# Kernel optimization log

Measured on AMD Instinct MI355X. Metric: run time of the kernel, lower is better.

The kernel has to match this reference:

```python
"""Hybrid bidirectional encoder layer (Griffin-style parallel branches with learned sigmoid gates).

Inputs:
  x   : (BATCH, SEQ, D_MODEL) float32 residual stream
  mem : (BATCH, MEM_TOKENS, D_MODEL) float32 fixed memory tokens
  per-layer parameters stacked on a leading DEPTH axis.
Output:
  (BATCH, SEQ, D_MODEL)

Per layer:
  h = RMSNorm(x)
  one combined input projection of h -> [attn q | attn k | attn v | gMLP z | memory q | 3 branch gates]
  branch A: GQA self-attention (QK-norm, 2-D axial rotary over the 64-wide token grid), bidirectional,
            swept in 128-query blocks
  branch B: chunked gMLP spatial gating, u * (W_s RMSNorm(v) + b) with a full 128x128 position-mixing
            matrix per channel group inside each 128-token chunk
  branch C: cross-attention (QK-norm) into the memory tokens
  each branch -> D_MODEL via its own projection, gated by sigmoid(h W_gate_b), summed, one output projection
  x = x + merged
  x = x + SquaredReLU-MLP(RMSNorm(x))
"""
import jax, jax.numpy as jnp
from jax import lax
import numpy as np

D_MODEL = 2048
BATCH = 1
SEQ = 8192
DEPTH = 1

HEAD_DIM = 128
N_Q_HEADS = 8
N_KV_HEADS = 2
Q_PER_KV = N_Q_HEADS // N_KV_HEADS
Q_BLOCK = 128
GRID_W = 64
ROPE_THETA = 10000.0
ROPE_PAIRS = HEAD_DIM // 4
GMLP_GROUPS = 4
GMLP_GROUP_DIM = 128
GMLP_WIDTH = GMLP_GROUPS * GMLP_GROUP_DIM
CHUNK = 128
MEM_TOKENS = 256
N_MEM_HEADS = 4
MEM_WIDTH = N_MEM_HEADS * HEAD_DIM
N_BRANCHES = 3
D_FF = 4 * D_MODEL
EPS = 1e-6

ATTN_Q_W = N_Q_HEADS * HEAD_DIM
ATTN_KV_W = N_KV_HEADS * HEAD_DIM
SPLITS = [ATTN_Q_W, ATTN_KV_W, ATTN_KV_W, 2 * GMLP_WIDTH, MEM_WIDTH, N_BRANCHES * D_MODEL]
IN_W = sum(SPLITS)
SPLIT_IDX = list(np.cumsum(SPLITS)[:-1].tolist())


def rms_norm(x, g):
    xf = x.astype(jnp.float32)
    y = xf * lax.rsqrt(jnp.mean(xf * xf, axis=-1, keepdims=True) + EPS)
    return (y * g.astype(jnp.float32)).astype(x.dtype)


def axial_rope_tables(S, dtype):
    rows = S // GRID_W
    t_row = jnp.repeat(jnp.arange(rows), GRID_W).astype(jnp.float32)
    t_col = jnp.tile(jnp.arange(GRID_W), rows).astype(jnp.float32)
    inv = ROPE_THETA ** (-jnp.arange(ROPE_PAIRS, dtype=jnp.float32) / ROPE_PAIRS)
    ar = t_row[:, None] * inv
    ac = t_col[:, None] * inv
    ang = jnp.concatenate([ar, ar, ac, ac], axis=-1)
    return jnp.cos(ang).astype(dtype), jnp.sin(ang).astype(dtype)


def apply_axial_rope(x, cos, sin):
    xs = x.reshape(*x.shape[:-1], 2, 2, ROPE_PAIRS)
    rot = jnp.stack([-xs[..., 1, :], xs[..., 0, :]], axis=-2).reshape(x.shape)
    return x * cos[None, :, None, :] + rot * sin[None, :, None, :]


def self_attention(q, k, v):
    B, S = q.shape[0], q.shape[1]
    nb = S // Q_BLOCK
    q = q * jnp.asarray(HEAD_DIM ** -0.5, q.dtype)
    qb = q.reshape(B, nb, Q_BLOCK, N_KV_HEADS, Q_PER_KV, HEAD_DIM).transpose(1, 0, 2, 3, 4, 5)

    def block(qblk):
        s = jnp.einsum('bqgrd,bkgd->bgrqk', qblk, k).astype(jnp.float32)
        p = jax.nn.softmax(s, axis=-1).astype(v.dtype)
        return jnp.einsum('bgrqk,bkgd->bqgrd', p, v)

    o = lax.map(block, qb)
    return o.transpose(1, 0, 2, 3, 4, 5).reshape(B, S, N_Q_HEADS * HEAD_DIM)


def chunked_gmlp(z, sgu_g, w_s, b_s):
    B, S = z.shape[0], z.shape[1]
    u, v = jnp.split(z, 2, axis=-1)
    v = rms_norm(v, sgu_g)
    vc = v.reshape(B, S // CHUNK, CHUNK, GMLP_GROUPS, GMLP_GROUP_DIM)
    mixed = jnp.einsum('gij,bcjgd->bcigd', w_s, vc) + b_s.T[None, None, :, :, None]
    return u * mixed.reshape(B, S, GMLP_WIDTH)


def memory_attention(qm, mem_n, w_mem_kv, mq_g, mk_g):
    B, S = qm.shape[0], qm.shape[1]
    M = mem_n.shape[1]
    km, vm = jnp.split(mem_n @ w_mem_kv, 2, axis=-1)
    qm = rms_norm(qm.reshape(B, S, N_MEM_HEADS, HEAD_DIM), mq_g) * jnp.asarray(HEAD_DIM ** -0.5, qm.dtype)
    km = rms_norm(km.reshape(B, M, N_MEM_HEADS, HEAD_DIM), mk_g)
    vm = vm.reshape(B, M, N_MEM_HEADS, HEAD_DIM)
    s = jnp.einsum('bshd,bmhd->bhsm', qm, km).astype(jnp.float32)
    p = jax.nn.softmax(s, axis=-1).astype(vm.dtype)
    return jnp.einsum('bhsm,bmhd->bshd', p, vm).reshape(B, S, MEM_WIDTH)


def setup_inputs(seed: int = 0) -> dict:
    key = jax.random.key(seed)
    ks = jax.random.split(key, 24)
    f32 = jnp.float32

    def w(k, shape, fan_in, scale=1.0):
        return jax.random.normal(k, shape, f32) * (scale * fan_in ** -0.5)

    def gain(k, shape):
        return 1.0 + 0.02 * jax.random.normal(k, shape, f32)

    L = DEPTH
    return {
        "x": jax.random.normal(ks[0], (BATCH, SEQ, D_MODEL), f32),
        "mem": jax.random.normal(ks[1], (BATCH, MEM_TOKENS, D_MODEL), f32),
        "norm_mix": gain(ks[2], (L, D_MODEL)),
        "w_in": w(ks[3], (L, D_MODEL, IN_W), D_MODEL),
        "q_norm": gain(ks[4], (L, HEAD_DIM)),
        "k_norm": gain(ks[5], (L, HEAD_DIM)),
        "sgu_norm": gain(ks[6], (L, GMLP_WIDTH)),
        "w_spatial": w(ks[7], (L, GMLP_GROUPS, CHUNK, CHUNK), CHUNK),
        "b_spatial": 1.0 + 0.02 * jax.random.normal(ks[8], (L, GMLP_GROUPS, CHUNK), f32),
        "mem_norm": gain(ks[9], (L, D_MODEL)),
        "w_mem_kv": w(ks[10], (L, D_MODEL, 2 * MEM_WIDTH), D_MODEL),
        "mq_norm": gain(ks[11], (L, HEAD_DIM)),
        "mk_norm": gain(ks[12], (L, HEAD_DIM)),
        "w_attn_o": w(ks[13], (L, ATTN_Q_W, D_MODEL), ATTN_Q_W),
        "w_gmlp_o": w(ks[14], (L, GMLP_WIDTH, D_MODEL), GMLP_WIDTH),
        "w_mem_o": w(ks[15], (L, MEM_WIDTH, D_MODEL), MEM_WIDTH),
        "w_out": w(ks[16], (L, D_MODEL, D_MODEL), D_MODEL, 0.5),
        "norm_ffn": gain(ks[17], (L, D_MODEL)),
        "w_ffn_up": w(ks[18], (L, D_MODEL, D_FF), D_MODEL),
        "w_ffn_down": w(ks[19], (L, D_FF, D_MODEL), D_FF, 0.5),
    }


def reference(x, mem, norm_mix, w_in, q_norm, k_norm, sgu_norm, w_spatial, b_spatial,
              mem_norm, w_mem_kv, mq_norm, mk_norm, w_attn_o, w_gmlp_o, w_mem_o, w_out,
              norm_ffn, w_ffn_up, w_ffn_down):
    B, S = x.shape[0], x.shape[1]
    cos, sin = axial_rope_tables(S, x.dtype)
    for l in range(DEPTH):
        h = rms_norm(x, norm_mix[l])
        proj = h @ w_in[l]
        q, k, v, zg, qm, gate_logits = jnp.split(proj, SPLIT_IDX, axis=-1)

        q = apply_axial_rope(rms_norm(q.reshape(B, S, N_Q_HEADS, HEAD_DIM), q_norm[l]), cos, sin)
        k = apply_axial_rope(rms_norm(k.reshape(B, S, N_KV_HEADS, HEAD_DIM), k_norm[l]), cos, sin)
        v = v.reshape(B, S, N_KV_HEADS, HEAD_DIM)
        y_attn = self_attention(q, k, v) @ w_attn_o[l]

        y_gmlp = chunked_gmlp(jax.nn.gelu(zg), sgu_norm[l], w_spatial[l], b_spatial[l]) @ w_gmlp_o[l]

        mem_n = rms_norm(mem, mem_norm[l])
        y_mem = memory_attention(qm, mem_n, w_mem_kv[l], mq_norm[l], mk_norm[l]) @ w_mem_o[l]

        g_a, g_g, g_m = jnp.split(jax.nn.sigmoid(gate_logits), N_BRANCHES, axis=-1)
        merged = g_a * y_attn + g_g * y_gmlp + g_m * y_mem
        x = x + merged @ w_out[l]

        h2 = rms_norm(x, norm_ffn[l])
        x = x + jnp.square(jax.nn.relu(h2 @ w_ffn_up[l])) @ w_ffn_down[l]
    return x
```

## Files before the change

kernel.hip:

```cpp
#include <hip/hip_runtime.h>
#include <hip/hip_cooperative_groups.h>
#include <cstdio>
#include <cstdint>
namespace cg = cooperative_groups;

#define LAS __attribute__((address_space(3)))
typedef unsigned short bf16_t;
typedef short bf16x8 __attribute__((ext_vector_type(8)));
typedef short s16x4 __attribute__((ext_vector_type(4)));
typedef float f32x4 __attribute__((ext_vector_type(4)));
typedef float f32x8 __attribute__((ext_vector_type(8)));
typedef float f32x16 __attribute__((ext_vector_type(16)));
typedef unsigned u32x4 __attribute__((ext_vector_type(4)));
typedef unsigned u32x2 __attribute__((ext_vector_type(2)));

constexpr int S = 8192, DM = 2048, INW = 9216, DFF = 8192, MEMT = 256;
constexpr float EPS = 1e-6f;
constexpr size_t MiB = 1024ull * 1024ull;
constexpr size_t WS_WDOWN = 0 * MiB, WS_WUP = 32 * MiB, WS_WOUT = 64 * MiB, WS_WCAT = 72 * MiB, WS_H = 80 * MiB  ,
                 WS_SMALL = 112 * MiB, WS_R0 = 116 * MiB  , WS_WMKV = 152 * MiB, WS_GATES = 156 * MiB,
                 WS_QMRAW = 252 * MiB, WS_VB = 268 * MiB, WS_UB = 272 * MiB, WS_END = 280 * MiB;
constexpr size_t SM_ROWSS = 0, SM_SSV = 32 * 1024, SM_MEMN = 64 * 1024, SM_KMRAW = SM_MEMN + 1 * MiB, SM_KMB = SM_KMRAW + 512 * 1024, SM_VMB = SM_KMB + 256 * 1024, SM_BAR = 2560 * 1024  , SM_CS = SM_BAR + 64 * 1024  , SM_SSQ = 3072 * 1024  ,
                 SM_ROWSSP = 3584 * 1024  , SM_SSVP = 3840 * 1024  ;
constexpr size_t R0_QB = 0  , R0_KB = 24 * MiB, R0_VN = 28 * MiB;
// ... 232 lines not shown
                    if (!isqm && wc == 0 && fq == 0) SSVP[(size_t)t * 2 + (pn - 8)] = tot[ai][m][0] + tot[ai][m][1]; }
            return;
        }
        int mode, ld, c0; bf16_t* base;
        if (pn == 5)      { base = Vb;    ld = 256;  c0 = 0; mode = 0; }
        else if (pn < 8)  { base = Ub;    ld = 512;  c0 = (pn - 6) * 256; mode = 1; }
        else              { base = GATES; ld = 6144; c0 = (pn - 12) * 256; mode = 2; }
#pragma unroll
        for (int ai = 0; ai < 2; ++ai)
#pragma unroll
            for (int m = 0; m < 4; ++m) { const size_t roff = (size_t)(row0 + ai * HALF + m * 16) * ld + c0 + cl;
#pragma unroll
                for (int bj = 0; bj < 2; ++bj) { f32x4 v0 = acc[ai][bj][m][0], v1 = acc[ai][bj][m][1];
                    if (mode == 1) {
#pragma unroll
                        for (int j = 0; j < 4; ++j) { v0[j] = gelu_tanh(v0[j]); v1[j] = gelu_tanh(v1[j]); } }
                    else if (mode == 2) {
#pragma unroll
                        for (int j = 0; j < 4; ++j) { v0[j] = sigmoidf_(v0[j]); v1[j] = sigmoidf_(v1[j]); } }
                    *(u32x4*)(base + roff + bj * HALF) = pack8(v0, v1); } }
    }
};
struct EpiMemKV {
    LAS float* xch;
    __device__ __forceinline__ void operator()(const f32x4 (&acc)[2][2][4][2], const Unit& u, int wr, int wc, int fr, int fq) const {
        CArgs* ap = ARGP(); unsigned char* ws = ap->ws; bf16_t* KMb = (bf16_t*)(ws + WS_SMALL + SM_KMB); bf16_t* VMb = (bf16_t*)(ws + WS_SMALL + SM_VMB); const float* mk_norm = ap->mk_norm;
        const int pn = u.pn; const int row0 = u.pm * BM + wr * 64 + fr, cl = wc * 32 + 8 * fq;
        float tot[2][4][2];
        if (pn < 2) head_ss_exchange(acc, xch, wr, wc, fr, fq, tot);
        const f32x4 g0 = *(const f32x4*)(mk_norm + cl), g1 = *(const f32x4*)(mk_norm + cl + 4);
#pragma unroll
        for (int ai = 0; ai < 2; ++ai)
#pragma unroll
            for (int m = 0; m < 4; ++m) { const size_t roff = (size_t)(pn & 1) * 65536 + (size_t)(row0 + ai * HALF + m * 16) * 256 + cl;
#pragma unroll
                for (int bj = 0; bj < 2; ++bj) { f32x4 v0 = acc[ai][bj][m][0], v1 = acc[ai][bj][m][1];
                    if (pn < 2) { const float r = __builtin_amdgcn_rsqf(tot[ai][m][bj] * (1.f / 128.f) + EPS); v0 = v0 * r * g0; v1 = v1 * r * g1; *(u32x4*)(KMb + roff + bj * HALF) = pack8(v0, v1); }
                    else { *(u32x4*)(VMb + roff + bj * HALF) = pack8(v0, v1); } } }
    }
};
__device__ __forceinline__ void unpack8(const u32x4 w, f32x4& lo, f32x4& hi) {
    lo[0] = __uint_as_float(w.x << 16); lo[1] = __uint_as_float(w.x & 0xffff0000u); lo[2] = __uint_as_float(w.y << 16); lo[3] = __uint_as_float(w.y & 0xffff0000u);
    hi[0] = __uint_as_float(w.z << 16); hi[1] = __uint_as_float(w.z & 0xffff0000u); hi[2] = __uint_as_float(w.w << 16); hi[3] = __uint_as_float(w.w & 0xffff0000u);
}
struct EpiBranch {
    __device__ __forceinline__ void operator()(f32x4 (&acc)[2][2][4][2], const Unit& u, int wr, int wc, int fr, int fq) const {
        unsigned char* ws = ARGP()->ws; const bf16_t* GATES = (const bf16_t*)(ws + WS_GATES); bf16_t* MERGED = (bf16_t*)(ws + WS_R0);
        const int br = u.tag; const int row0 = u.pm * BM + wr * 64 + fr, col0 = u.pn * BM + wc * 32 + 8 * fq;
        const bf16_t* gp = GATES + (size_t)row0 * 6144 + br * 2048 + col0;
#pragma unroll
        for (int ai = 0; ai < 2; ++ai) {
            u32x4 ga[4][2], gb[4][2];
#pragma unroll
            for (int m = 0; m < 4; ++m)
#pragma unroll
                for (int bj = 0; bj < 2; ++bj) { const bf16_t* p = gp + (size_t)(ai * HALF + m * 16) * 6144 + bj * HALF;
                    ga[m][bj] = *(const u32x4*)p; if (br < 2) gb[m][bj] = *(const u32x4*)(p + 2048); }
#pragma unroll
            for (int m = 0; m < 4; ++m)
#pragma unroll
                for (int bj = 0; bj < 2; ++bj) { f32x4 g0, g1; unpack8(ga[m][bj], g0, g1);
                    if (br < 2) { f32x4 h0, h1; unpack8(gb[m][bj], h0, h1);
#pragma unroll
                        for (int j = 0; j < 4; ++j) { g0[j] *= __builtin_amdgcn_rcpf(h0[j]); g1[j] *= __builtin_amdgcn_rcpf(h1[j]); }
                        acc[ai][bj][m][0] *= g0; acc[ai][bj][m][1] *= g1; }
                    else { *(u32x4*)(MERGED + (size_t)(row0 + ai * HALF + m * 16) * DM + col0 + bj * HALF) = pack8(acc[ai][bj][m][0] * g0, acc[ai][bj][m][1] * g1); } }
        }
    }
};
struct ResidInit {
    int which;
    __device__ __forceinline__ void operator()(f32x4 (&acc)[2][2][4][2], const Unit& u, int wr, int wc, int fr, int fq) const {
        CArgs* ap = ARGP(); const float* R = which ? (const float*)ap->out : ap->x;
        const int row0 = u.pm * BM + wr * 64 + fr, col0 = u.pn * BM + wc * 32 + 8 * fq;
#pragma unroll
        for (int ai = 0; ai < 2; ++ai)
#pragma unroll
            for (int m = 0; m < 4; ++m)
#pragma unroll
                for (int bj = 0; bj < 2; ++bj) { const float* p = R + (size_t)(row0 + ai * HALF + m * 16) * DM + col0 + bj * HALF; acc[ai][bj][m][0] = *(const f32x4*)p; acc[ai][bj][m][1] = *(const f32x4*)(p + 4); }
    }
};
struct EpiOut {
    LAS float* xch; f32x4 g[2][2];
    int gpn;
    __device__ __forceinline__ void operator()(const f32x4 (&acc)[2][2][4][2], const Unit& u, int wr, int wc, int fr, int fq) const {
        CArgs* ap = ARGP(); unsigned char* ws = ap->ws; const float* G = ap->norm_ffn; float* X1 = ap->out; bf16_t* A2 = (bf16_t*)(ws + WS_H); float* ROWSSP = (float*)(ws + WS_SMALL + SM_ROWSSP);
        float tot[2][4][2];
        head_ss_exchange(acc, xch, wr, wc, fr, fq, tot);
        const int row0 = u.pm * BM + wr * 64 + fr, col0 = u.pn * BM + wc * 32 + 8 * fq;
        f32x4 gl[2][2];
        if (u.pn == gpn) {
#pragma unroll
            for (int bj = 0; bj < 2; ++bj) { gl[bj][0] = g[bj][0]; gl[bj][1] = g[bj][1]; }
        } else {
#pragma unroll
            for (int bj = 0; bj < 2; ++bj) { gl[bj][0] = *(const f32x4*)(G + col0 + bj * HALF); gl[bj][1] = *(const f32x4*)(G + col0 + bj * HALF + 4); }
        }
#pragma unroll
        for (int ai = 0; ai < 2; ++ai)
#pragma unroll
            for (int m = 0; m < 4; ++m) { const int row = row0 + ai * HALF + m * 16;
#pragma unroll
                for (int bj = 0; bj < 2; ++bj) { const size_t off = (size_t)row * DM + col0 + bj * HALF;
                    const f32x4 v0 = acc[ai][bj][m][0], v1 = acc[ai][bj][m][1];
                    *(f32x4*)(X1 + off) = v0; *(f32x4*)(X1 + off + 4) = v1;
                    *(u32x4*)(A2 + off) = pack8(v0 * gl[bj][0], v1 * gl[bj][1]); }
                if (wc == 0 && fq == 0) ROWSSP[(size_t)row * 8 + u.pn] = tot[ai][m][0] + tot[ai][m][1]; }
    }
};
struct EpiUp {
    int pm0; float rs0[2][4];
    __device__ static __forceinline__ void load_rs(const float* ROWSSP, int row0, float (&rs)[2][4]) {
        float rsv[2][4];
#pragma unroll
        for (int ai = 0; ai < 2; ++ai)
#pragma unroll
            for (int m = 0; m < 4; ++m) { const float* pp = ROWSSP + (size_t)(row0 + ai * HALF + m * 16) * 8; const f32x4 pa = *(const f32x4*)pp, pb = *(const f32x4*)(pp + 4);
                rsv[ai][m] = ((pa[0] + pa[1]) + (pa[2] + pa[3])) + ((pb[0] + pb[1]) + (pb[2] + pb[3])); }
#pragma unroll
        for (int ai = 0; ai < 2; ++ai)
#pragma unroll
            for (int m = 0; m < 4; ++m) rs[ai][m] = __builtin_amdgcn_rsqf(rsv[ai][m] * (1.0f / DM) + EPS);
    }
    __device__ __forceinline__ void operator()(const f32x4 (&acc)[2][2][4][2], const Unit& u, int wr, int wc, int fr, int fq) const {
        unsigned char* ws = ARGP()->ws; const float* ROWSSP = (const float*)(ws + WS_SMALL + SM_ROWSSP); bf16_t* U2 = (bf16_t*)(ws + WS_R0);
        const int row0 = u.pm * BM + wr * 64 + fr, col0 = u.pn * BM + wc * 32 + 8 * fq;
        float rs[2][4];
        if (u.pm == pm0) {
#pragma unroll
            for (int ai = 0; ai < 2; ++ai)
#pragma unroll
                for (int m = 0; m < 4; ++m) rs[ai][m] = rs0[ai][m];
        } else load_rs(ROWSSP, row0, rs);
#pragma unroll
        for (int ai = 0; ai < 2; ++ai)
#pragma unroll
            for (int m = 0; m < 4; ++m) { const int row = row0 + ai * HALF + m * 16;
#pragma unroll
                for (int bj = 0; bj < 2; ++bj) { f32x4 v0 = acc[ai][bj][m][0] * rs[ai][m], v1 = acc[ai][bj][m][1] * rs[ai][m];
#pragma unroll
                    for (int j = 0; j < 4; ++j) { const float a = fmaxf(v0[j], 0.f), b = fmaxf(v1[j], 0.f); v0[j] = a * a; v1[j] = b * b; }
                    *(u32x4*)(U2 + (size_t)row * DFF + col0 + bj * HALF) = pack8(v0, v1); } }
    }
};
struct EpiDown {
    __device__ __forceinline__ void operator()(const f32x4 (&acc)[2][2][4][2], const Unit& u, int wr, int wc, int fr, int fq) const {
        float* OUT = ARGP()->out;
        const int row0 = u.pm * BM + wr * 64 + fr, col0 = u.pn * BM + wc * 32 + 8 * fq;
#pragma unroll
        for (int ai = 0; ai < 2; ++ai)
#pragma unroll
            for (int m = 0; m < 4; ++m)
#pragma unroll
                for (int bj = 0; bj < 2; ++bj) { float* p = OUT + (size_t)(row0 + ai * HALF + m * 16) * DM + col0 + bj * HALF; *(f32x4*)p = acc[ai][bj][m][0]; *(f32x4*)(p + 4) = acc[ai][bj][m][1]; }
    }
};
}

namespace att {
constexpr int D = 128, NW = 8, QBLK = 32, KVBLK = 64;
constexpr float SCALE = 0.088388347648318440f;
constexpr float THR = 8.f;
constexpr size_t SHM_V = KVBLK * D * 2, SHM_K = KVBLK * D * 2, SHM_ATTN = 2 * SHM_V + 2 * SHM_K + NW * 64 * 4;
#define KSWZ(row, colB) ((row) * 256 + ((colB) ^ (((row) & 7) << 4)))
#define SBAR() __builtin_amdgcn_sched_barrier(0)
__device__ __forceinline__ int crow(int r, int hi) { return (r & 3) + 8 * (r >> 2) + 4 * hi; }
__device__ __forceinline__ void partialSM(f32x16& p0, f32x16& p1, float& m_reg, float& mn, float& alpha) {
  constexpr float C = SCALE * 1.4426950408889634f;
  float pmax = p0[0];
#pragma unroll
  for (int r = 1; r < 16; ++r) pmax = fmaxf(pmax, p0[r]);
#pragma unroll
  for (int r = 0; r < 16; ++r) pmax = fmaxf(pmax, p1[r]);
  { auto rr = __builtin_amdgcn_permlane32_swap(__float_as_uint(pmax), __float_as_uint(pmax), false, false);
    pmax = fmaxf(__uint_as_float(rr[0]), __uint_as_float(rr[1])); }
  if (__builtin_expect(__all(pmax - m_reg <= THR / SCALE), 1)) { mn = m_reg; alpha = 1.f; }
  else { mn = fmaxf(m_reg, pmax); alpha = __builtin_amdgcn_exp2f((m_reg - mn) * C); m_reg = mn; }
  float mnC = -mn * C;
#pragma unroll
  for (int r = 0; r < 16; ++r) p0[r] = fmaf(p0[r], C, mnC);
#pragma unroll
  for (int r = 0; r < 16; ++r) p1[r] = fmaf(p1[r], C, mnC);
#pragma unroll
  for (int r = 0; r < 16; ++r) p0[r] = __builtin_amdgcn_exp2f(p0[r]);
}
__device__ __forceinline__ void finishSM(f32x16& p0, f32x16& p1, float alpha, float& l_reg, bf16x8& pa0, bf16x8& pa1, bf16x8& pa2, bf16x8& pa3) {
#pragma unroll
  for (int r = 0; r < 16; ++r) p1[r] = __builtin_amdgcn_exp2f(p1[r]);
  float ps = 0;
#pragma unroll
  for (int r = 0; r < 16; ++r) ps += p0[r];
#pragma unroll
  for (int r = 0; r < 16; ++r) ps += p1[r];
  { auto rr = __builtin_amdgcn_permlane32_swap(__float_as_uint(ps), __float_as_uint(ps), false, false);
    ps = __uint_as_float(rr[0]) + __uint_as_float(rr[1]); }
  l_reg = l_reg * alpha + ps;
#define PK4(P, BASE, OUT) do { unsigned a0 = cvt_pk_bf16(P[BASE + 0], P[BASE + 1]), a1 = cvt_pk_bf16(P[BASE + 2], P[BASE + 3]);   \
    unsigned b0 = cvt_pk_bf16(P[BASE + 4], P[BASE + 5]), b1 = cvt_pk_bf16(P[BASE + 6], P[BASE + 7]);                              \
    auto r0 = __builtin_amdgcn_permlane32_swap(a0, b0, false, false); auto r1 = __builtin_amdgcn_permlane32_swap(a1, b1, false, false); \
    u32x4 w = {r0[0], r1[0], r0[1], r1[1]}; OUT = *reinterpret_cast<bf16x8*>(&w); } while (0)
  PK4(p0, 0, pa0); PK4(p0, 8, pa1); PK4(p1, 0, pa2); PK4(p1, 8, pa3);
#undef PK4
}
__device__ __forceinline__ void qkt(f32x16& p0, f32x16& p1, const bf16_t* Ks, const bf16x8* qr, int r32, int hi) {
  p0 = f32x16{}; p1 = f32x16{};
#pragma unroll
  for (int d0 = 0; d0 < 8; ++d0) { int cb = (d0 * 16 + hi * 8) * 2;
    bf16x8 b0 = *reinterpret_cast<const bf16x8*>((const char*)Ks + KSWZ(r32, cb));
    bf16x8 b1 = *reinterpret_cast<const bf16x8*>((const char*)Ks + KSWZ(32 + r32, cb));
    p0 = __builtin_amdgcn_mfma_f32_32x32x16_bf16(b0, qr[d0], p0, 0, 0, 0);
    p1 = __builtin_amdgcn_mfma_f32_32x32x16_bf16(b1, qr[d0], p1, 0, 0, 0); }
}
__device__ __forceinline__ int v_st(int k, int c) { const int kk = (k & ~0xC) | ((k & 4) << 1) | ((k & 8) >> 1); return ((kk >> 3) * 4 + (c >> 5)) * 512 + ((kk & 7) * 32 + (c & 31)) * 2; }
__device__ __forceinline__ int v_rd_base(int lane) { return ((lane & 3) << 3) | (((lane >> 2) & 3) << 6) | (((lane >> 4) & 1) << 5) | (((lane >> 5) & 1) << 8); }
constexpr int v_rd_off(int d0, int ks, int half) { return d0 * 512 + ks * 4096 + half * 2048; }
template <int OFF> __device__ __forceinline__ s16x4 tr_read(int vb) {
  s16x4 r; asm volatile("ds_read_b64_tr_b16 %0, %1 offset:%2" : "=&v"(r) : "v"(vb), "i"(OFF) : "memory"); return r;
}
template <int D0> __device__ __forceinline__ void pv_one(f32x16& od, int vb, bf16x8 pa0, bf16x8 pa1, bf16x8 pa2, bf16x8 pa3) {
  const s16x4 l0 = tr_read<v_rd_off(D0, 0, 0)>(vb), h0 = tr_read<v_rd_off(D0, 0, 1)>(vb), l1 = tr_read<v_rd_off(D0, 1, 0)>(vb), h1 = tr_read<v_rd_off(D0, 1, 1)>(vb);
  const s16x4 l2 = tr_read<v_rd_off(D0, 2, 0)>(vb), h2 = tr_read<v_rd_off(D0, 2, 1)>(vb), l3 = tr_read<v_rd_off(D0, 3, 0)>(vb), h3 = tr_read<v_rd_off(D0, 3, 1)>(vb);
  asm volatile("s_waitcnt lgkmcnt(0)" ::: "memory"); SBAR();
#define PK(L, H) (bf16x8){L[0], L[1], L[2], L[3], H[0], H[1], H[2], H[3]}
  od = __builtin_amdgcn_mfma_f32_32x32x16_bf16(pa0, PK(l0, h0), od, 0, 0, 0);
  od = __builtin_amdgcn_mfma_f32_32x32x16_bf16(pa1, PK(l1, h1), od, 0, 0, 0);
  od = __builtin_amdgcn_mfma_f32_32x32x16_bf16(pa2, PK(l2, h2), od, 0, 0, 0);
  od = __builtin_amdgcn_mfma_f32_32x32x16_bf16(pa3, PK(l3, h3), od, 0, 0, 0);
#undef PK
}
__device__ __forceinline__ void pv_d0(f32x16* o, int vb, bf16x8 pa0, bf16x8 pa1, bf16x8 pa2, bf16x8 pa3) {
  pv_one<0>(o[0], vb, pa0, pa1, pa2, pa3); pv_one<1>(o[1], vb, pa0, pa1, pa2, pa3); pv_one<2>(o[2], vb, pa0, pa1, pa2, pa3); pv_one<3>(o[3], vb, pa0, pa1, pa2, pa3);
}
template <int LDQ, int LDK, int LDO>
__device__ __forceinline__ void attn_dense_body(const bf16_t* __restrict__ Qb, const bf16_t* __restrict__ Kh, const bf16_t* __restrict__ Vh,
                                                bf16_t* __restrict__ Ob, int seq, char* lds, const float* __restrict__ ssq, const int tid) {
  const int wid = tid >> 6, lane = tid & 63, r32 = lane & 31, hi = lane >> 5;
  bf16_t* V_lds = (bf16_t*)lds; bf16_t* K_lds = (bf16_t*)(lds + 2 * SHM_V);
  float* ws = (float*)(lds + 2 * SHM_V + 2 * SHM_K) + wid * 64; float* li_l = ws; float* al_l = ws + 32;
  float m_reg = -1e30f, l_reg = 0; f32x16 o[4] = {}; bf16x8 qr[8];
  const bf16_t* Qw = Qb + (long)(wid * QBLK + r32) * LDQ + hi * 8;
  const float rq = __builtin_amdgcn_rsqf(ssq[(wid * QBLK + r32) * 16] * (1.f / 128.f) + EPS);
#pragma unroll
  for (int d0 = 0; d0 < 8; ++d0) { const u32x4 w = *reinterpret_cast<const u32x4*>(Qw + d0 * 16); f32x4 lo, hi2; pg8::unpack8(w, lo, hi2);
    const u32x4 o = pg8::pack8(lo * rq, hi2 * rq); qr[d0] = *reinterpret_cast<const bf16x8*>(&o); }
  const int sr = tid >> 4, sc = (tid & 15) * 8, vst0 = v_st(sr, sc), vst1 = v_st(32 + sr, sc);
  const int vb0 = (int)(uintptr_t)V_lds + v_rd_base(lane);
  struct { bf16x8 vs0, vs1, ks0, ks1; } sr_[2];
#define SLOAD(i, k0) do { sr_[i].vs0 = *reinterpret_cast<const bf16x8*>(&Vh[(long)((k0) + sr) * LDK + sc]); sr_[i].vs1 = *reinterpret_cast<const bf16x8*>(&Vh[(long)((k0) + 32 + sr) * LDK + sc]); \
    sr_[i].ks0 = *reinterpret_cast<const bf16x8*>(&Kh[(long)((k0) + sr) * LDK + sc]); sr_[i].ks1 = *reinterpret_cast<const bf16x8*>(&Kh[(long)((k0) + 32 + sr) * LDK + sc]); } while (0)
#define SWRITE(b, i) do { *(bf16x8*)((char*)V_lds + (b) * SHM_V + vst0) = sr_[i].vs0;          \
    *(bf16x8*)((char*)V_lds + (b) * SHM_V + vst1) = sr_[i].vs1; int kc = sc * 2;               \
    *(bf16x8*)((char*)K_lds + (b) * SHM_K + KSWZ(sr, kc)) = sr_[i].ks0;                       \
    *(bf16x8*)((char*)K_lds + (b) * SHM_K + KSWZ(32 + sr, kc)) = sr_[i].ks1; } while (0)
#define SWAIT() asm volatile("s_waitcnt vmcnt(4)" ::: "memory")
#define RESC(a) do { if (__any((a) < 1.f)) { if (hi == 0) al_l[r32] = (a); asm volatile("s_waitcnt lgkmcnt(0)" ::: "memory"); \
    _Pragma("unroll") for (int d = 0; d < 4; ++d) _Pragma("unroll") for (int r = 0; r < 16; ++r) o[d][r] *= al_l[crow(r, hi)]; } } while (0)
  f32x16 pA0, pA1, pB0, pB1; float mnA, mnB, alA, alB; bf16x8 pa0, pa1, pa2, pa3; const int NT = seq / KVBLK;
  constexpr int SE = 0, SO = 1;
  SLOAD(SE, 0); asm volatile("s_waitcnt vmcnt(0)" ::: "memory"); SWRITE(0, SE); __syncthreads();
  qkt(pA0, pA1, K_lds, qr, r32, hi); partialSM(pA0, pA1, m_reg, mnA, alA);
  SLOAD(SO, KVBLK); if (2 < NT) SLOAD(SE, 2 * KVBLK);
  SWAIT(); SWRITE(1, SO); __syncthreads();
  for (int j = 1; j + 1 < NT; j += 2) {
    SBAR(); qkt(pB0, pB1, (bf16_t*)((char*)K_lds + SHM_K), qr, r32, hi);
    finishSM(pA0, pA1, alA, l_reg, pa0, pa1, pa2, pa3); SBAR();
    SLOAD(SO, (j + 2) * KVBLK); SBAR();
    pv_d0(o, vb0, pa0, pa1, pa2, pa3); partialSM(pB0, pB1, m_reg, mnB, alB);
    __syncthreads(); SWAIT(); SWRITE(0, SE);
    RESC(alB); __syncthreads();
    SBAR(); qkt(pA0, pA1, K_lds, qr, r32, hi);
    finishSM(pB0, pB1, alB, l_reg, pa0, pa1, pa2, pa3); SBAR();
    if (j + 3 < NT) SLOAD(SE, (j + 3) * KVBLK); SBAR();
    pv_d0(o, vb0 + (int)SHM_V, pa0, pa1, pa2, pa3); partialSM(pA0, pA1, m_reg, mnA, alA);
    __syncthreads(); SWAIT(); SWRITE(1, SO);
    RESC(alA); __syncthreads();
  }
  SBAR(); qkt(pB0, pB1, (bf16_t*)((char*)K_lds + SHM_K), qr, r32, hi);
  finishSM(pA0, pA1, alA, l_reg, pa0, pa1, pa2, pa3); SBAR();
  pv_d0(o, vb0, pa0, pa1, pa2, pa3); partialSM(pB0, pB1, m_reg, mnB, alB);
  __syncthreads(); RESC(alB);
  finishSM(pB0, pB1, alB, l_reg, pa0, pa1, pa2, pa3); SBAR();
  pv_d0(o, vb0 + (int)SHM_V, pa0, pa1, pa2, pa3);
  if (hi == 0) li_l[r32] = l_reg; asm volatile("s_waitcnt lgkmcnt(0)" ::: "memory");
  float rli[16];
#pragma unroll
  for (int r = 0; r < 16; ++r) rli[r] = __builtin_amdgcn_rcpf(li_l[crow(r, hi)]);
  bf16_t* Ow = Ob + (long)(wid * QBLK) * LDO;
#pragma unroll
  for (int r = 0; r < 16; ++r) { int orow = crow(r, hi);
#pragma unroll
    for (int d0 = 0; d0 < 4; ++d0) Ow[(long)orow * LDO + d0 * 32 + r32] = (bf16_t)(cvt_pk_bf16(o[d0][r] * rli[r], 0.f) & 0xffffu); }
  __syncthreads();
#undef SLOAD
#undef SWRITE
#undef SWAIT
#undef RESC
}
}

__device__ __forceinline__ void transpose_item(const float* __restrict__ W, int N, bf16_t* __restrict__ WT, int ldt, int koff, LAS float* scr, int kb, int nb, int lane, int nperm) {
    const int k0 = 64 * kb, n0 = 64 * nb, lr = lane >> 4, lc = (lane & 15) * 4;
    const float* p = W + (size_t)(k0 + lr) * N + n0 + lc; const size_t step = (size_t)4 * N;
    f32x4 v[16];
#pragma unroll
    for (int i = 0; i < 16; ++i) { v[i] = *(const f32x4*)p; p += step; }
#pragma unroll
    for (int i = 0; i < 16; ++i) { LAS float* d = scr + (4 * i + lr) * 65 + lc; d[0] = v[i][0]; d[1] = v[i][1]; d[2] = v[i][2]; d[3] = v[i][3]; }
    asm volatile("s_waitcnt lgkmcnt(0)" ::: "memory");
    const int c = lane & 7;
#pragma unroll
    for (int j = 0; j < 8; ++j) { const int n = (lane >> 3) + 8 * j; const LAS float* s = scr + (8 * c) * 65 + n;
        u32x4 o; o.x = cvt_pk_bf16(s[0 * 65], s[1 * 65]); o.y = cvt_pk_bf16(s[2 * 65], s[3 * 65]); o.z = cvt_pk_bf16(s[4 * 65], s[5 * 65]); o.w = cvt_pk_bf16(s[6 * 65], s[7 * 65]);
        const int dn = (n0 < nperm) ? n0 + 8 * ((n & 31) >> 2) + 4 * (n >> 5) + (n & 3) : n0 + n;
        *(u32x4*)(WT + (size_t)dn * ldt + koff + k0 + 8 * c) = o; }
    asm volatile("s_waitcnt lgkmcnt(0)" ::: "memory");
}
__device__ __forceinline__ void rms_row_to_bf16(const float* __restrict__ xrow, const float* __restrict__ g, bf16_t* __restrict__ orow, int lane) {
    const f32x4* xr = (const f32x4*)xrow + lane; const f32x4* gr = (const f32x4*)g + lane;
    f32x4 v[8]; float s = 0.f;
#pragma unroll
    for (int j = 0; j < 8; ++j) { v[j] = xr[64 * j]; s += (v[j][0] * v[j][0] + v[j][1] * v[j][1]) + (v[j][2] * v[j][2] + v[j][3] * v[j][3]); }
    const float r = __builtin_amdgcn_rsqf(wave_sum(s) * (1.f / DM) + EPS);
    u32x2* o8 = (u32x2*)orow + lane;
#pragma unroll
    for (int j = 0; j < 8; ++j) { const f32x4 gg = gr[64 * j]; u32x2 w; w.x = cvt_pk_bf16(v[j][0] * r * gg[0], v[j][1] * r * gg[1]); w.y = cvt_pk_bf16(v[j][2] * r * gg[2], v[j][3] * r * gg[3]); o8[64 * j] = w; }
}
__device__ __forceinline__ void sincos_pos(float af, float& s, float& c) {
    const double a = (double)af;
    const double n = __builtin_rint(a * 0.63661977236758134308);
    const double r = __builtin_fma(-n, 1.57079632679489661923, a) - n * 6.12323399573676603587e-17;
    const double r2 = r * r;
    double ps = -2.5052108385441718775e-08; ps = ps * r2 + 2.7557319223985890653e-06; ps = ps * r2 - 1.9841269841269841270e-04; ps = ps * r2 + 8.3333333333333333333e-03; ps = ps * r2 - 1.6666666666666666667e-01;
    const double sr = r + r * r2 * ps;
    double pc = 2.0876756987868098979e-09; pc = pc * r2 - 2.7557319223985890653e-07; pc = pc * r2 + 2.4801587301587301587e-05; pc = pc * r2 - 1.3888888888888888889e-03; pc = pc * r2 + 4.1666666666666666667e-02; pc = pc * r2 - 0.5;
    const double cr = 1.0 + r2 * pc;
    const int q = ((int)n) & 3;
    const double ss = (q & 1) ? cr : sr, cc = (q & 1) ? sr : cr;
    s = (float)((q & 2) ? -ss : ss); c = (float)(((q + 1) & 2) ? -cc : cc);
}

constexpr int I_IN = (DM / 64) * (INW / 64), I_MKV = (DM / 64) * (1024 / 64), I_AO = (1024 / 64) * (DM / 64), I_GO = (512 / 64) * (DM / 64), I_MO = I_GO,
              I_OUT = (DM / 64) * (DM / 64), I_UP = (DM / 64) * (DFF / 64), I_DN = (DFF / 64) * (DM / 64);
constexpr int IT_EARLY = I_IN + I_MKV, NITEMS = IT_EARLY + I_AO + I_GO + I_MO + I_OUT + I_UP + I_DN, IT_P0 = IT_EARLY;

#define XB_TMO      128
#define XB_XCNT(j)  (256  + 64 * (j))
#define XB_XSUB(j)  (1280 + 64 * (j))
#define XB_XGEN(j)  (2304 + 64 * (j))
#define XB_TOP      3328
#define XB_TOPGEN   3392
#define XCD_BAR_WORDS 3456
#define XB_SPIN_CAP (1u << 18)
__device__ __forceinline__ unsigned xb_ld(unsigned* p)              { return __hip_atomic_load(p, __ATOMIC_RELAXED, __HIP_MEMORY_SCOPE_AGENT); }
__device__ __forceinline__ unsigned xb_add(unsigned* p, unsigned v) { return __hip_atomic_fetch_add(p, v, __ATOMIC_RELAXED, __HIP_MEMORY_SCOPE_AGENT); }
__device__ __forceinline__ unsigned xb_xcc_id() { return (unsigned)__builtin_amdgcn_s_getreg((3 << 11) | 20) & 0xFu; }
#define XB_SPIN(cond, bar) do { unsigned _sp = 0; while (cond) { __builtin_amdgcn_s_sleep(1); \
    if ((++_sp & 255u) == 0u) { if (xb_ld(&(bar)[XB_TMO])) break; if (_sp > XB_SPIN_CAP) { atomicAdd(&(bar)[XB_TMO], 1u); break; } } } } while (0)
struct XcdBarrier { unsigned* bar; unsigned x; volatile LAS unsigned* st; };
__device__ __forceinline__ XcdBarrier xcd_barrier_post(unsigned* bar, volatile LAS unsigned* st) {
    XcdBarrier b; b.bar = bar; b.x = xb_xcc_id(); b.st = st;
    if (threadIdx.x == 0) (void)xb_add(&bar[XB_XCNT(b.x)], 1u);
    return b;
// ... 104 lines not shown
        { pg8::Gemm g{Hb, WinT, DM}; pg8::InProjOrder So; So.init(S, INW, DM, G, bx);
          pg8::EpiInProj E{xch};
          pg8::gemm_phase(lds, g, So, E, tid); }
        { pg8::Gemm g{MEMN, WmkvT, DM}; pg8::StaticOrder So; So.init(MEMT, 1024, DM, G, (bx + G / 2) % G);
          pg8::EpiMemKV E{xch};
          pg8::gemm_phase(lds, g, So, E, tid); }
        if (bx >= G / 2 + 4) {
            LAS float* scr = (LAS float*)(lds + wave * 16640);
            TRANSPOSE_ITEMS(IT_P0, NITEMS, (bx - G / 2 - 4) * 8 + wave, (G - G / 2 - 4) * 8)
            __syncthreads();
        }
    }
    SYNC(1);


    if (IN(3)) { PHASE_ENTER();
#ifndef P3_MASK
#define P3_MASK 7
#endif
        if (P3_MASK & 1) for (int w = bx; w < 384; w += G) {
            const bool self = w < 256; const int h = self ? (w & 7) : (w & 3), qb = self ? (w >> 3) : ((w - 256) >> 2);
            const bf16_t* Qp = Qb + (size_t)qb * 256 * 1536 + (self ? h * 128 : 1024 + h * 128);
            const bf16_t* Kp = self ? Kb + (h >> 2) * 128 : KMb + (size_t)(h >> 1) * 65536 + (h & 1) * 128;
            const bf16_t* Vp = self ? Vb + (h >> 2) * 128 : VMb + (size_t)(h >> 1) * 65536 + (h & 1) * 128;
            bf16_t* Op = XCAT + (size_t)qb * 256 * 2048 + (self ? h * 128 : 1536 + h * 128);
            att::attn_dense_body<1536, 256, 2048>(Qp, Kp, Vp, Op, self ? S : MEMT, (char*)lds_raw, SSQ + (size_t)qb * 256 * 16 + (self ? h : 8 + h), tid);
        }
        if ((P3_MASK & 4) && bx >= G / 2) for (int w = bx - G / 2; w < 256; w += G - G / 2) {
            const int c = w >> 2, g = w & 3; LAS bf16_t* vt = (LAS bf16_t*)lds; constexpr int PITCH = 144;
            const int fr = lane & 15, fq = lane >> 4, i0 = wave * 16;
            {
                u32x4 vst[4];
#pragma unroll
                for (int q = 0; q < 4; ++q) { const int ch = tid + q * 512, jr = ch >> 4, dc = (ch & 15) * 8; vst[q] = *(const u32x4*)(GVb + (size_t)(c * 128 + jr) * 512 + g * 128 + dc); }
                const float* wsr = a.w_spatial + (size_t)g * 128 * 128 + (size_t)(i0 + fr) * 128 + fq * 8;
                f32x4 wv[4][2], sv[4][2];
#pragma unroll
                for (int ks = 0; ks < 4; ++ks) { wv[ks][0] = *(const f32x4*)(wsr + ks * 32); wv[ks][1] = *(const f32x4*)(wsr + ks * 32 + 4);
                    const float* sp = SSVP + ((size_t)c * 128 + ks * 32 + fq * 8) * 2; const f32x4 p0 = *(const f32x4*)sp, p1 = *(const f32x4*)(sp + 4), p2 = *(const f32x4*)(sp + 8), p3 = *(const f32x4*)(sp + 12);
                    sv[ks][0] = (f32x4){p0[0] + p0[1], p0[2] + p0[3], p1[0] + p1[1], p1[2] + p1[3]}; sv[ks][1] = (f32x4){p2[0] + p2[1], p2[2] + p2[3], p3[0] + p3[1], p3[2] + p3[3]}; }
                const size_t t = (size_t)c * 128 + i0 + fr;
                const float bs = a.b_spatial[g * 128 + i0 + fr];
                u32x2 ubv[8]; f32x4 sg[8];
#pragma unroll
                for (int n = 0; n < 8; ++n) { ubv[n] = *(const u32x2*)(Ub + t * 512 + g * 128 + n * 16 + fq * 4); sg[n] = *(const f32x4*)(a.sgu_norm + g * 128 + n * 16 + fq * 4); }
#pragma unroll
                for (int q = 0; q < 4; ++q) { const int ch = tid + q * 512, jr = ch >> 4, dc = (ch & 15) * 8; LAS bf16_t* p = vt + dc * PITCH + jr;
                    p[0 * PITCH] = (bf16_t)(vst[q].x & 0xffffu); p[1 * PITCH] = (bf16_t)(vst[q].x >> 16); p[2 * PITCH] = (bf16_t)(vst[q].y & 0xffffu); p[3 * PITCH] = (bf16_t)(vst[q].y >> 16);
                    p[4 * PITCH] = (bf16_t)(vst[q].z & 0xffffu); p[5 * PITCH] = (bf16_t)(vst[q].z >> 16); p[6 * PITCH] = (bf16_t)(vst[q].w & 0xffffu); p[7 * PITCH] = (bf16_t)(vst[q].w >> 16); }
                __syncthreads();
                f32x4 acc[8];
#pragma unroll
                for (int n = 0; n < 8; ++n) acc[n] = (f32x4){0.f, 0.f, 0.f, 0.f};
#pragma unroll
                for (int ks = 0; ks < 4; ++ks) {
                    f32x4 w0 = wv[ks][0], w1 = wv[ks][1];
#pragma unroll
                    for (int e = 0; e < 4; ++e) { w0[e] *= __builtin_amdgcn_rsqf(sv[ks][0][e] * (1.f / 512.f) + EPS); w1[e] *= __builtin_amdgcn_rsqf(sv[ks][1][e] * (1.f / 512.f) + EPS); }
                    const u32x4 aw = pg8::pack8(w0, w1); const bf16x8 wf = *reinterpret_cast<const bf16x8*>(&aw);
#pragma unroll
                    for (int n = 0; n < 8; ++n) { const bf16x8 vf = *(const LAS bf16x8*)(vt + (n * 16 + fr) * PITCH + ks * 32 + fq * 8);
                        acc[n] = __builtin_amdgcn_mfma_f32_16x16x32_bf16(vf, wf, acc[n], 0, 0, 0); }
                }
#pragma unroll
                for (int n = 0; n < 8; ++n) { f32x4 o;
                    o[0] = __uint_as_float(ubv[n].x << 16) * (acc[n][0] * sg[n][0] + bs); o[1] = __uint_as_float(ubv[n].x & 0xffff0000u) * (acc[n][1] * sg[n][1] + bs);
                    o[2] = __uint_as_float(ubv[n].y << 16) * (acc[n][2] * sg[n][2] + bs); o[3] = __uint_as_float(ubv[n].y & 0xffff0000u) * (acc[n][3] * sg[n][3] + bs);
                    *(u32x2*)(XCAT + t * 2048 + 1024 + g * 128 + n * 16 + fq * 4) = pg8::pack4(o); }
                __syncthreads();
            }
        }
    }
    SYNC(3);

    if (IN(4)) { PHASE_ENTER();
        pg8::Gemm g{XCAT, WcatT, DM}; pg8::BranchOrder So; So.init(S, DM, G, bx);
        pg8::EpiBranch E{};
        pg8::gemm_phase(lds, g, So, E, tid);
    }
    SYNC(4);

    if (IN(5)) { PHASE_ENTER();
        pg8::Gemm g{MERGED, WoutT, DM}; pg8::StaticOrder So; So.init(S, DM, DM, G, bx);
        pg8::EpiOut E; E.xch = xch; { pg8::Unit u0; E.gpn = So.next(0, u0) ? u0.pn : -1; const int wid_ = tid >> 6; const int c0_ = (E.gpn < 0 ? 0 : E.gpn) * 256 + (wid_ & 3) * 32 + 8 * (lane >> 4);
#pragma unroll
            for (int bj = 0; bj < 2; ++bj) { E.g[bj][0] = *(const f32x4*)(a.norm_ffn + c0_ + bj * 128); E.g[bj][1] = *(const f32x4*)(a.norm_ffn + c0_ + bj * 128 + 4); } }
        pg8::gemm_phase(lds, g, So, E, tid, pg8::ResidInit{0});
    }
    SYNC(5);

    if (IN(6)) { PHASE_ENTER();
        pg8::Gemm g{A2, WupT, DM}; pg8::StaticOrder So; So.init(S, DFF, DM, G, bx);
        pg8::EpiUp E; { pg8::Unit u0; E.pm0 = So.next(0, u0) ? u0.pm : -1;
            const int wid_ = tid >> 6; pg8::EpiUp::load_rs((const float*)(ws + WS_SMALL + SM_ROWSSP), (E.pm0 < 0 ? 0 : E.pm0) * 256 + (wid_ >> 2) * 64 + (lane & 15), E.rs0); }
        pg8::gemm_phase(lds, g, So, E, tid);
    }
    SYNC(6);

    if (IN(7)) { PHASE_ENTER();
        pg8::Gemm g{U2, WdownT, DFF}; pg8::StaticOrder So; So.init(S, DM, DFF, G, bx);
        pg8::EpiDown E{};
        pg8::gemm_phase(lds, g, So, E, tid, pg8::ResidInit{1});
    }
#undef IN
#undef SYNC
#undef a
}

extern "C" void kernel_launch(void* const* d_in, const int* in_sizes, int n_in, void* d_out, int out_size, void* d_ws, size_t ws_size, hipStream_t stream) {
    static int grid = 0;
    if (grid == 0) {
        if (n_in != 20 || in_sizes[0] != S * DM || out_size != S * DM || ws_size < WS_END) {
            fprintf(stderr, "kernel_launch: unexpected shapes: n_in %d in0 %d out %d ws %zu (need %zu)\n", n_in, n_in > 0 ? in_sizes[0] : -1, out_size, ws_size, (size_t)WS_END); grid = -1; return; }
        int dev = 0, cus = 0, per_cu = 0;
        hipGetDevice(&dev); hipDeviceGetAttribute(&cus, hipDeviceAttributeMultiprocessorCount, dev);
        if (hipFuncSetAttribute((const void*)fwd_megakernel, hipFuncAttributeMaxDynamicSharedMemorySize, LDS_BYTES) != hipSuccess) { fprintf(stderr, "kernel_launch: hipFuncSetAttribute failed\n"); grid = -1; return; }
        if (hipOccupancyMaxActiveBlocksPerMultiprocessor(&per_cu, (const void*)fwd_megakernel, 512, LDS_BYTES) != hipSuccess || per_cu < 1) { fprintf(stderr, "kernel_launch: occupancy query failed (%d)\n", per_cu); grid = -1; return; }
        grid = cus;
        fprintf(stderr, "kernel_launch: cus %d per_cu %d grid %d\n", cus, per_cu, grid);
    }
    if (grid < 0) return;
    Args a{};
    const float** f = (const float**)&a;
    for (int i = 0; i < 20; ++i) f[i] = (const float*)d_in[i];
    a.out = (float*)d_out; a.ws = (unsigned char*)d_ws;
#ifndef PROBE_A
#define PROBE_A 8
#define PROBE_B 8
#endif
    hipError_t e = hipSuccess;
    for (int li = 0; li < (PROBE_A < 8 || PROBE_B < 8 ? 2 : 1); ++li) {
        a.ph_lo = li == 0 ? 0 : PROBE_B; a.ph_hi = li == 0 ? PROBE_A : 8;
        if (hipMemsetAsync((char*)d_ws + WS_SMALL + SM_BAR, 0, XCD_BAR_WORDS * 4, stream) != hipSuccess) { fprintf(stderr, "kernel_launch: memset failed\n"); return; }
        void* args[] = {&a};
        e = hipLaunchCooperativeKernel((const void*)fwd_megakernel, dim3(grid), dim3(512), args, LDS_BYTES, stream);
        if (e != hipSuccess) break;
    }
    if (e != hipSuccess) fprintf(stderr, "kernel_launch: cooperative launch failed: %s (grid %d)\n", hipGetErrorString(e), grid);
}
```

Baseline: 1.260 ms.

## Interleave online-softmax max/exp work into PV MFMA sequence in attention

Adds a pv_sm routine that splits the PV matmul into four 32-column blocks and places the partial softmax work between them: row max, cross-lane max exchange, rescale factor, scaling and exp2. sched_group_barrier hints pin the MFMA and VALU ordering so the math can hide under the matrix-core latency. It replaces the separate pv_d0 plus partialSM calls in the main attention loop. It also drops the preloaded norm_ffn gain cache in the out-projection epilogue and reloads the gains per tile, which simplifies the code but adds a few global loads.

```diff
diff --git a/kernel.hip b/kernel.hip
--- a/kernel.hip
+++ b/kernel.hip
@@ -338,21 +338,15 @@
     }
 };
 struct EpiOut {
-    LAS float* xch; f32x4 g[2][2];
-    int gpn;
+    LAS float* xch;
     __device__ __forceinline__ void operator()(const f32x4 (&acc)[2][2][4][2], const Unit& u, int wr, int wc, int fr, int fq) const {
         CArgs* ap = ARGP(); unsigned char* ws = ap->ws; const float* G = ap->norm_ffn; float* X1 = ap->out; bf16_t* A2 = (bf16_t*)(ws + WS_H); float* ROWSSP = (float*)(ws + WS_SMALL + SM_ROWSSP);
         float tot[2][4][2];
         head_ss_exchange(acc, xch, wr, wc, fr, fq, tot);
         const int row0 = u.pm * BM + wr * 64 + fr, col0 = u.pn * BM + wc * 32 + 8 * fq;
-        f32x4 gl[2][2];
-        if (u.pn == gpn) {
-#pragma unroll
-            for (int bj = 0; bj < 2; ++bj) { gl[bj][0] = g[bj][0]; gl[bj][1] = g[bj][1]; }
-        } else {
-#pragma unroll
-            for (int bj = 0; bj < 2; ++bj) { gl[bj][0] = *(const f32x4*)(G + col0 + bj * HALF); gl[bj][1] = *(const f32x4*)(G + col0 + bj * HALF + 4); }
-        }
+        f32x4 g[2][2];
+#pragma unroll
+        for (int bj = 0; bj < 2; ++bj) { g[bj][0] = *(const f32x4*)(G + col0 + bj * HALF); g[bj][1] = *(const f32x4*)(G + col0 + bj * HALF + 4); }
 #pragma unroll
         for (int ai = 0; ai < 2; ++ai)
 #pragma unroll
@@ -361,7 +355,7 @@
                 for (int bj = 0; bj < 2; ++bj) { const size_t off = (size_t)row * DM + col0 + bj * HALF;
                     const f32x4 v0 = acc[ai][bj][m][0], v1 = acc[ai][bj][m][1];
                     *(f32x4*)(X1 + off) = v0; *(f32x4*)(X1 + off + 4) = v1;
-                    *(u32x4*)(A2 + off) = pack8(v0 * gl[bj][0], v1 * gl[bj][1]); }
+                    *(u32x4*)(A2 + off) = pack8(v0 * g[bj][0], v1 * g[bj][1]); }
                 if (wc == 0 && fq == 0) ROWSSP[(size_t)row * 8 + u.pn] = tot[ai][m][0] + tot[ai][m][1]; }
     }
 };
@@ -485,6 +479,56 @@
   od = __builtin_amdgcn_mfma_f32_32x32x16_bf16(pa3, PK(l3, h3), od, 0, 0, 0);
 #undef PK
 }
+#define PV_BLOCK_READS(D0) \
+  const s16x4 l0_##D0 = tr_read<v_rd_off(D0, 0, 0)>(vb), h0_##D0 = tr_read<v_rd_off(D0, 0, 1)>(vb), l1_##D0 = tr_read<v_rd_off(D0, 1, 0)>(vb), h1_##D0 = tr_read<v_rd_off(D0, 1, 1)>(vb); \
+  const s16x4 l2_##D0 = tr_read<v_rd_off(D0, 2, 0)>(vb), h2_##D0 = tr_read<v_rd_off(D0, 2, 1)>(vb), l3_##D0 = tr_read<v_rd_off(D0, 3, 0)>(vb), h3_##D0 = tr_read<v_rd_off(D0, 3, 1)>(vb);
+#define PKV(L, H) (bf16x8){L[0], L[1], L[2], L[3], H[0], H[1], H[2], H[3]}
+#define PV_BLOCK_MMA(D0) \
+  asm volatile("s_waitcnt lgkmcnt(0)" ::: "memory"); SBAR(); \
+  o[D0] = __builtin_amdgcn_mfma_f32_32x32x16_bf16(pa0, PKV(l0_##D0, h0_##D0), o[D0], 0, 0, 0); \
+  o[D0] = __builtin_amdgcn_mfma_f32_32x32x16_bf16(pa1, PKV(l1_##D0, h1_##D0), o[D0], 0, 0, 0); \
+  o[D0] = __builtin_amdgcn_mfma_f32_32x32x16_bf16(pa2, PKV(l2_##D0, h2_##D0), o[D0], 0, 0, 0); \
+  o[D0] = __builtin_amdgcn_mfma_f32_32x32x16_bf16(pa3, PKV(l3_##D0, h3_##D0), o[D0], 0, 0, 0);
+#define SGB4(NV) do { __builtin_amdgcn_sched_group_barrier(0x008, 1, 0); __builtin_amdgcn_sched_group_barrier(0x002, NV, 0); __builtin_amdgcn_sched_group_barrier(0x008, 1, 0); __builtin_amdgcn_sched_group_barrier(0x002, NV, 0); \
+    __builtin_amdgcn_sched_group_barrier(0x008, 1, 0); __builtin_amdgcn_sched_group_barrier(0x002, NV, 0); __builtin_amdgcn_sched_group_barrier(0x008, 1, 0); __builtin_amdgcn_sched_group_barrier(0x002, NV, 0); } while (0)
+__device__ __forceinline__ void pv_sm(f32x16* o, int vb, bf16x8 pa0, bf16x8 pa1, bf16x8 pa2, bf16x8 pa3, f32x16& p0, f32x16& p1, float& m_reg, float& mn, float& alpha) {
+  constexpr float C = SCALE * 1.4426950408889634f;
+  { PV_BLOCK_READS(0)
+    PV_BLOCK_MMA(0)
+    float pmax = p0[0];
+#pragma unroll
+    for (int r = 1; r < 16; ++r) pmax = fmaxf(pmax, p0[r]);
+    mn = pmax;
+    SGB4(2); }
+  { PV_BLOCK_READS(1)
+    PV_BLOCK_MMA(1)
+    float pmax = mn;
+#pragma unroll
+    for (int r = 0; r < 16; ++r) pmax = fmaxf(pmax, p1[r]);
+    mn = pmax;
+    SGB4(2); }
+  { auto rr = __builtin_amdgcn_permlane32_swap(__float_as_uint(mn), __float_as_uint(mn), false, false);
+    const float pmax = fmaxf(__uint_as_float(rr[0]), __uint_as_float(rr[1]));
+    const bool keep = __all(pmax - m_reg <= THR / SCALE);
+    mn = keep ? m_reg : fmaxf(m_reg, pmax); alpha = __builtin_amdgcn_exp2f((m_reg - mn) * C); m_reg = mn; }
+  { PV_BLOCK_READS(2)
+    PV_BLOCK_MMA(2)
+    const float mnC = -mn * C;
+#pragma unroll
+    for (int r = 0; r < 16; ++r) p0[r] = fmaf(p0[r], C, mnC);
+#pragma unroll
+    for (int r = 0; r < 16; ++r) p1[r] = fmaf(p1[r], C, mnC);
+    SGB4(8); }
+  { PV_BLOCK_READS(3)
+    PV_BLOCK_MMA(3)
+#pragma unroll
+    for (int r = 0; r < 16; ++r) p0[r] = __builtin_amdgcn_exp2f(p0[r]);
+    SGB4(4); }
+}
+#undef SGB4
+#undef PV_BLOCK_READS
+#undef PV_BLOCK_MMA
+#undef PKV
 __device__ __forceinline__ void pv_d0(f32x16* o, int vb, bf16x8 pa0, bf16x8 pa1, bf16x8 pa2, bf16x8 pa3) {
   pv_one<0>(o[0], vb, pa0, pa1, pa2, pa3); pv_one<1>(o[1], vb, pa0, pa1, pa2, pa3); pv_one<2>(o[2], vb, pa0, pa1, pa2, pa3); pv_one<3>(o[3], vb, pa0, pa1, pa2, pa3);
 }
@@ -522,19 +566,19 @@
     SBAR(); qkt(pB0, pB1, (bf16_t*)((char*)K_lds + SHM_K), qr, r32, hi);
     finishSM(pA0, pA1, alA, l_reg, pa0, pa1, pa2, pa3); SBAR();
     SLOAD(SO, (j + 2) * KVBLK); SBAR();
-    pv_d0(o, vb0, pa0, pa1, pa2, pa3); partialSM(pB0, pB1, m_reg, mnB, alB);
+    pv_sm(o, vb0, pa0, pa1, pa2, pa3, pB0, pB1, m_reg, mnB, alB);
     __syncthreads(); SWAIT(); SWRITE(0, SE);
     RESC(alB); __syncthreads();
     SBAR(); qkt(pA0, pA1, K_lds, qr, r32, hi);
     finishSM(pB0, pB1, alB, l_reg, pa0, pa1, pa2, pa3); SBAR();
     if (j + 3 < NT) SLOAD(SE, (j + 3) * KVBLK); SBAR();
-    pv_d0(o, vb0 + (int)SHM_V, pa0, pa1, pa2, pa3); partialSM(pA0, pA1, m_reg, mnA, alA);
+    pv_sm(o, vb0 + (int)SHM_V, pa0, pa1, pa2, pa3, pA0, pA1, m_reg, mnA, alA);
     __syncthreads(); SWAIT(); SWRITE(1, SO);
     RESC(alA); __syncthreads();
   }
   SBAR(); qkt(pB0, pB1, (bf16_t*)((char*)K_lds + SHM_K), qr, r32, hi);
   finishSM(pA0, pA1, alA, l_reg, pa0, pa1, pa2, pa3); SBAR();
-  pv_d0(o, vb0, pa0, pa1, pa2, pa3); partialSM(pB0, pB1, m_reg, mnB, alB);
+  pv_sm(o, vb0, pa0, pa1, pa2, pa3, pB0, pB1, m_reg, mnB, alB);
   __syncthreads(); RESC(alB);
   finishSM(pB0, pB1, alB, l_reg, pa0, pa1, pa2, pa3); SBAR();
   pv_d0(o, vb0 + (int)SHM_V, pa0, pa1, pa2, pa3);
@@ -805,9 +849,7 @@
 
     if (IN(5)) { PHASE_ENTER();
         pg8::Gemm g{MERGED, WoutT, DM}; pg8::StaticOrder So; So.init(S, DM, DM, G, bx);
-        pg8::EpiOut E; E.xch = xch; { pg8::Unit u0; E.gpn = So.next(0, u0) ? u0.pn : -1; const int wid_ = tid >> 6; const int c0_ = (E.gpn < 0 ? 0 : E.gpn) * 256 + (wid_ & 3) * 32 + 8 * (lane >> 4);
-#pragma unroll
-            for (int bj = 0; bj < 2; ++bj) { E.g[bj][0] = *(const f32x4*)(a.norm_ffn + c0_ + bj * 128); E.g[bj][1] = *(const f32x4*)(a.norm_ffn + c0_ + bj * 128 + 4); } }
+        pg8::EpiOut E{xch};
         pg8::gemm_phase(lds, g, So, E, tid, pg8::ResidInit{0});
     }
     SYNC(5);
```

After: 1.254 ms, median of 2. No clear change (-0.4%).
